# Kernel optimization log

Measured on AMD Instinct MI355X. Metric: run time of the kernel, lower is better.

The kernel has to match this reference:

```python
import math
import jax
import jax.numpy as jnp
from jax import lax
import numpy as np

D_MODEL = 1024
BATCH = 4
SEQ = 4096
DEPTH = 2
DEC_BATCH = 128
DEC_SEQ = 1
PAST_LEN = 8192

GDN_HEADS = 4
GDN_DK = 128
GDN_DV = 128
GDN_CHUNK = 64
CONV_W = 4
LRU_WIDTH = 512
LRU_BLOCKS = 8
LRU_BW = LRU_WIDTH // LRU_BLOCKS
LRU_C = 8.0
SWA_HEADS = 16
SWA_KV_HEADS = 4
SWA_HEAD_DIM = 64
SWA_GROUP = SWA_HEADS // SWA_KV_HEADS
WINDOW = 128
REL_BUCKETS = 32
REL_MAX_DIST = 128
PEER_HEADS = 8
PEER_N_KEYS = 128
PEER_N_EXPERTS = PEER_N_KEYS ** 2
PEER_D_QUERY = 256
PEER_D_SUB = PEER_D_QUERY // 2
PEER_TOPK = 16
PEER_BLOCK = 128
DN_ALPHA = (2 * DEPTH) ** 0.25
DN_BETA = (8 * DEPTH) ** -0.25
LN_EPS = 1e-5
N_AB = (DEPTH + 1) // 2
N_C = DEPTH // 2
GDN_QK_W = GDN_HEADS * GDN_DK
GDN_V_W = GDN_HEADS * GDN_DV
GDN_CONV_CH = 2 * GDN_QK_W + GDN_V_W
AB_IN_COLS = GDN_CONV_CH + GDN_V_W + 2 * GDN_HEADS + 2 * LRU_WIDTH
AB_MIX_W = GDN_V_W + LRU_WIDTH
SWA_Q_W = SWA_HEADS * SWA_HEAD_DIM
SWA_KV_W = SWA_KV_HEADS * SWA_HEAD_DIM
C_IN_COLS = SWA_Q_W + 2 * SWA_KV_W


F32 = jnp.float32


def layer_norm(x, g, b):
    xf = x.astype(F32)
    mu = xf.mean(-1, keepdims=True)
    var = jnp.square(xf - mu).mean(-1, keepdims=True)
    return ((xf - mu) * lax.rsqrt(var + LN_EPS) * g + b).astype(x.dtype)


def causal_conv(x, w, buf, bias=None):
    xp = jnp.concatenate([buf.astype(x.dtype), x], axis=1)
    t_len = x.shape[1]
    y = sum(xp[:, i:i + t_len] * w[i] for i in range(CONV_W))
    if bias is not None:
        y = y + bias
    return y, xp[:, -(CONV_W - 1):]


def l2_normalize(x):
    return x * lax.rsqrt(jnp.sum(x * x, axis=-1, keepdims=True) + 1e-6)


def gated_delta_rule(q, k, v, g, beta, s0):
    bsz, t_len, n_h, _ = q.shape
    n_chunks = -(-t_len // GDN_CHUNK)
    pad = n_chunks * GDN_CHUNK - t_len

    def chunks(t):
        t = jnp.pad(t, [(0, 0), (0, pad)] + [(0, 0)] * (t.ndim - 2))
        t = t.reshape((bsz, n_chunks, GDN_CHUNK) + t.shape[2:])
        return jnp.moveaxis(t, 3, 1)

    q, k, v, g, beta = (chunks(t) for t in (q, k, v, g, beta))
    idx = jnp.arange(GDN_CHUNK)
    incl = idx[:, None] >= idx[None, :]
    strict = idx[:, None] > idx[None, :]
    gc = jnp.cumsum(g, axis=-1)
    decay = jnp.exp(jnp.where(incl, gc[..., :, None] - gc[..., None, :], -jnp.inf))
    kb = k * beta[..., None]
    lower = jnp.where(strict, jnp.einsum('bhncd,bhnsd->bhncs', kb, k) * decay, 0.0)
    rhs = jnp.concatenate([v * beta[..., None], kb * jnp.exp(gc)[..., None]], axis=-1)
    sol = lax.linalg.triangular_solve(lower, rhs, left_side=True, lower=True, unit_diagonal=True)
    u, w = sol[..., :GDN_DV], sol[..., GDN_DV:]
    qk = jnp.einsum('bhncd,bhnsd->bhncs', q, k) * decay

    def step(s, inp):
        q_c, k_c, u_c, w_c, gc_c, qk_c = inp
        v_new = u_c - jnp.einsum('bhcd,bhde->bhce', w_c, s)
        o = (jnp.einsum('bhcd,bhde->bhce', q_c * jnp.exp(gc_c)[..., None], s)
             + jnp.einsum('bhcs,bhse->bhce', qk_c, v_new))
        g_last = gc_c[..., -1:]
        s = (s * jnp.exp(g_last)[..., None]
             + jnp.einsum('bhcd,bhce->bhde', k_c * jnp.exp(g_last - gc_c)[..., None], v_new))
        return s, o

    xs = tuple(jnp.moveaxis(t, 2, 0) for t in (q, k, u, w, gc, qk))
    s_last, o = lax.scan(step, s0, xs)
    o = jnp.moveaxis(o, 0, 2).reshape(bsz, n_h, n_chunks * GDN_CHUNK, GDN_DV)[:, :, :t_len]
    return jnp.moveaxis(o, 1, 2), s_last


def _lru_combine(e1, e2):
    return e1[0] * e2[0], e2[0] * e1[1] + e2[1]


def rg_lru(x, h0, w_r, b_r, w_i, b_i, lam):
    bsz, t_len, _ = x.shape
    xf = x.astype(F32)
    xb = xf.reshape(bsz, t_len, LRU_BLOCKS, LRU_BW)
    r = jax.nn.sigmoid(jnp.einsum('btnc,ncd->btnd', xb, w_r).reshape(bsz, t_len, LRU_WIDTH) + b_r)
    i = jax.nn.sigmoid(jnp.einsum('btnc,ncd->btnd', xb, w_i).reshape(bsz, t_len, LRU_WIDTH) + b_i)
    log_a = -LRU_C * r * jax.nn.softplus(-lam.astype(F32))
    a = jnp.exp(log_a)
    b = jnp.sqrt(-jnp.expm1(2.0 * log_a)) * (i * xf)
    b = b.at[:, 0].add(a[:, 0] * h0.astype(F32))
    _, h = lax.associative_scan(_lru_combine, (a, b), axis=1)
    return h, h[:, -1]


def ab_mixer(x, s0, gdn_buf, h0, lru_buf, w_in, gdn_conv_w, gdn_a_log, gdn_dt_bias, gdn_norm_w,
             lru_conv_w, lru_conv_b, lru_w_r, lru_b_r, lru_w_i, lru_b_i, lru_lam, w_out):
    bsz, t_len, _ = x.shape
    proj = x @ w_in
    splits = np.cumsum([GDN_CONV_CH, GDN_V_W, GDN_HEADS, GDN_HEADS, LRU_WIDTH]).tolist()
    qkv, z, a_raw, b_raw, xr, gate = jnp.split(proj, splits, axis=-1)
    qkv, gdn_buf_new = causal_conv(qkv, gdn_conv_w, gdn_buf)
    qkv = jax.nn.silu(qkv).astype(F32)
    q, k, v = jnp.split(qkv, [GDN_QK_W, 2 * GDN_QK_W], axis=-1)
    q = l2_normalize(q.reshape(bsz, t_len, GDN_HEADS, GDN_DK)) * (GDN_DK ** -0.5)
    k = l2_normalize(k.reshape(bsz, t_len, GDN_HEADS, GDN_DK))
    v = v.reshape(bsz, t_len, GDN_HEADS, GDN_DV)
    beta = jax.nn.sigmoid(b_raw.astype(F32))
    g = -jnp.exp(gdn_a_log.astype(F32)) * jax.nn.softplus(a_raw.astype(F32) + gdn_dt_bias)
    o, s_new = gated_delta_rule(q, k, v, g, beta, s0.astype(F32))
    o = o * lax.rsqrt(jnp.mean(o * o, axis=-1, keepdims=True) + 1e-6) * gdn_norm_w
    o = o * jax.nn.silu(z.astype(F32).reshape(bsz, t_len, GDN_HEADS, GDN_DV))
    o_a = o.reshape(bsz, t_len, GDN_V_W).astype(x.dtype)
    xr, lru_buf_new = causal_conv(xr, lru_conv_w, lru_buf, lru_conv_b)
    h, h_last = rg_lru(xr, h0, lru_w_r, lru_b_r, lru_w_i, lru_b_i, lru_lam)
    o_b = (jax.nn.gelu(gate.astype(F32)) * h).astype(x.dtype)
    y = jnp.concatenate([o_a, o_b], axis=-1) @ w_out
    return y, s_new, gdn_buf_new, h_last, lru_buf_new


def t5_bucket(rel):
    n = jnp.maximum(rel, 0)
    exact = REL_BUCKETS // 2
    nf = jnp.maximum(n, 1).astype(F32)
    large = exact + (jnp.log(nf / exact) / math.log(REL_MAX_DIST / exact)
                     * (REL_BUCKETS - exact)).astype(jnp.int32)
    return jnp.where(n < exact, n, jnp.minimum(large, REL_BUCKETS - 1))


def swa_project(x, w_in, b_in):
    bsz, t_len, _ = x.shape
    proj = x @ w_in + b_in
    q, k, v = jnp.split(proj, [SWA_Q_W, SWA_Q_W + SWA_KV_W], axis=-1)
    return (q.reshape(bsz, t_len, SWA_KV_HEADS, SWA_GROUP, SWA_HEAD_DIM),
            k.reshape(bsz, t_len, SWA_KV_HEADS, SWA_HEAD_DIM),
            v.reshape(bsz, t_len, SWA_KV_HEADS, SWA_HEAD_DIM))


def banded_attention(q, k, v, qpos, kpos, rel_bias, sinks):
    n_blk, n_q = qpos.shape
    n_k = kpos.shape[1]
    rel = qpos[:, :, None] - kpos[:, None, :]
    mask = (rel >= 0) & (rel < WINDOW) & (kpos[:, None, :] >= 0)
    bias = rel_bias.astype(F32)[t5_bucket(rel)]
    bias = bias.reshape(n_blk, n_q, n_k, SWA_KV_HEADS, SWA_GROUP).transpose(0, 3, 4, 1, 2)
    logits = (jnp.einsum('bnqhgd,bnkhd->bnhgqk', q.astype(F32), k.astype(F32)) * (SWA_HEAD_DIM ** -0.5)
              + bias[None])
    logits = jnp.where(mask[None, :, None, None], logits, -jnp.inf)
    sink = sinks.astype(F32).reshape(SWA_KV_HEADS, SWA_GROUP)[None, None, :, :, None, None]
    m = jnp.maximum(logits.max(-1, keepdims=True), sink)
    p = jnp.exp(logits - m)
    probs = p / (p.sum(-1, keepdims=True) + jnp.exp(sink - m))
    return jnp.einsum('bnhgqk,bnkhd->bnqhgd', probs, v.astype(F32))


def swa_prompt(x, w_in, b_in, sinks, w_out, b_out, rel_bias):
    bsz, t_len, _ = x.shape
    q, k, v = swa_project(x, w_in, b_in)
    n_blk = t_len // WINDOW

    def key_blocks(t):
        tp = jnp.concatenate([jnp.zeros_like(t[:, :WINDOW]), t], axis=1)
        prev = tp[:, :t_len].reshape((bsz, n_blk, WINDOW) + t.shape[2:])
        cur = tp[:, WINDOW:].reshape((bsz, n_blk, WINDOW) + t.shape[2:])
        return jnp.concatenate([prev, cur], axis=2)

    base = jnp.arange(n_blk)[:, None] * WINDOW
    qpos = base + jnp.arange(WINDOW)[None, :]
    kpos = base - WINDOW + jnp.arange(2 * WINDOW)[None, :]
    qb = q.reshape(bsz, n_blk, WINDOW, SWA_KV_HEADS, SWA_GROUP, SWA_HEAD_DIM)
    o = banded_attention(qb, key_blocks(k), key_blocks(v), qpos, kpos, rel_bias, sinks)
    y = o.reshape(bsz, t_len, SWA_Q_W).astype(x.dtype) @ w_out + b_out
    return y, k[:, -WINDOW:], v[:, -WINDOW:]


def swa_sample(x, k_buf, v_buf, w_in, b_in, sinks, w_out, b_out, rel_bias):
    bsz, t_len, _ = x.shape
    q, k, v = swa_project(x, w_in, b_in)
    wb = k_buf.shape[1]
    kc = jnp.concatenate([k_buf.astype(k.dtype), k], axis=1)
    vc = jnp.concatenate([v_buf.astype(v.dtype), v], axis=1)
    qpos = (PAST_LEN + jnp.arange(t_len))[None, :]
    kpos = (PAST_LEN - wb + jnp.arange(wb + t_len))[None, :]
    o = banded_attention(q[:, None], kc[:, None], vc[:, None], qpos, kpos, rel_bias, sinks)[:, 0]
    y = o.reshape(bsz, t_len, SWA_Q_W).astype(x.dtype) @ w_out + b_out
    return y, kc[:, -wb:], vc[:, -wb:]


def peer(x, w_q, sub_keys, u_tab, v_tab):
    shp = x.shape
    t = x.reshape(-1, D_MODEL)
    n_tok = t.shape[0]
    n_blocks = -(-n_tok // PEER_BLOCK)
    t = jnp.pad(t, ((0, n_blocks * PEER_BLOCK - n_tok), (0, 0)))
# ... rest of the reference not shown
```

## Files before the change

### kernel.hip

```cpp
#include <hip/hip_runtime.h>
#include <hip/hip_cooperative_groups.h>
#include <cstdio>
#include <cstdint>
namespace cg = cooperative_groups;

namespace pg8 {
#define PG8_LAS __attribute__((address_space(3)))
typedef unsigned short bf16_t;
typedef short bf16x8 __attribute__((ext_vector_type(8)));
typedef float f32x4 __attribute__((ext_vector_type(4)));
typedef unsigned u32x4 __attribute__((ext_vector_type(4)));
constexpr int BM = 256, BK = 64, HALF = 128, HTB = HALF * BK * 2  , STAGE_BYTES = 8 * HTB, NXCD = 8, WGM = 8;

__host__ __device__ __forceinline__ int lds_byte(int r, int c) { const int st = (r >> 4) * 2 + (c >> 5), rr = r & 15, cc = c & 31, ob = rr * 64 + cc * 2; return st * 1024 + (ob ^ (((ob >> 9) & 1) << 5)); }
__host__ __device__ __forceinline__ void stage_rc(int b, int& R, int& C) { const int st = b / 1024, sb = b % 1024, swz = sb ^ (((sb >> 9) & 1) << 5); R = (st >> 1) * 16 + swz / 64; C = (st & 1) * 32 + (swz % 64) / 2; }
__host__ __device__ __forceinline__ int perm32(int rho) { const int n = rho >> 4, i = rho & 15; return 8 * (i >> 2) + 4 * n + (i & 3); }

struct Unit { int pm, pn; };
struct Gemm { const bf16_t* A; const bf16_t* Bt; int M, N, K; };

struct StaticOrder {
    int nM, nN, nwg, G, c;
    __host__ __device__ void init(int M, int N, int G_, int c_) { nM = M / BM; nN = N / BM; nwg = nM * nN; G = G_; c = c_; }
    __host__ __device__ bool next(int i, Unit& u) const {
// ... 1276 lines not shown
        for (int ii = 0; ii < 8; ++ii) {
            const int i = i0 + ii;
            float xt[6], s[6];
#pragma unroll
            for (int c = 0; c < 6; ++c) xt[c] = bf2f(xraw[ii][c]);
#pragma unroll
            for (int c = 0; c < 6; ++c) { const float y_ = cw[0][c] * xw[0][c] + cw[1][c] * xw[1][c] + cw[2][c] * xw[2][c] + cw[3][c] * xt[c]; s[c] = y_ * __frcp_rn(1.0f + __expf(-y_)); }
            const float qs = rsqrtf(wave_sum(s[0] * s[0] + s[1] * s[1]) + 1e-6f) * 0.08838834764831845f;
            const float ks = rsqrtf(wave_sum(s[2] * s[2] + s[3] * s[3]) + 1e-6f);
            Qb[i * 136 + lane] = (bf16)f2bf(s[0] * qs); Qb[i * 136 + 64 + lane] = (bf16)f2bf(s[1] * qs);
            Kb[i * 136 + lane] = (bf16)f2bf(s[2] * ks); Kb[i * 136 + 64 + lane] = (bf16)f2bf(s[3] * ks);
            Vb[i * 136 + lane] = (bf16)f2bf(s[4]);      Vb[i * 136 + 64 + lane] = (bf16)f2bf(s[5]);
            if (n == 63 && i >= 61) {
#pragma unroll
                for (int c = 0; c < 6; ++c) p_gdn_conv[((size_t)b * 3 + (i - 61)) * 1536 + cols[c]] = xt[c];
            }
#pragma unroll
            for (int c = 0; c < 6; ++c) { xw[0][c] = xw[1][c]; xw[1][c] = xw[2][c]; xw[2][c] = xt[c]; }
        }
    }
    __syncthreads();
    {
        const int mi = wave >> 1;
        bf16x8_t aK[4], aQ[4];
#pragma unroll
        for (int ks = 0; ks < 4; ++ks) { aK[ks] = *(const bf16x8_t*)(Kb + (mi * 16 + fr) * 136 + ks * 32 + 8 * fq); aQ[ks] = *(const bf16x8_t*)(Qb + (mi * 16 + fr) * 136 + ks * 32 + 8 * fq); }
#pragma unroll
        for (int nn = 0; nn < 2; ++nn) {
            const int nj = (wave & 1) * 2 + nn;
            f32x4 accK = (f32x4){0.f, 0.f, 0.f, 0.f}, accQ = accK;
#pragma unroll
            for (int ks = 0; ks < 4; ++ks) { const bf16x8_t bk = *(const bf16x8_t*)(Kb + (nj * 16 + fr) * 136 + ks * 32 + 8 * fq); accK = mfma16(aK[ks], bk, accK); accQ = mfma16(aQ[ks], bk, accQ); }
            const int j = nj * 16 + fr; const float gj = gcs[j];
#pragma unroll
            for (int r = 0; r < 4; ++r) {
                const int i = mi * 16 + 4 * fq + r;
                const float dec = i >= j ? expf(gcs[i] - gj) : 0.f;
                Ls[j * 68 + i] = i > j ? bets[i] * accK[r] * dec : 0.f;
                QKs[i * 72 + j] = (bf16)f2bf(i >= j ? accQ[r] * dec : 0.f);
            }
        }
    }
    __syncthreads();
    if (wave < 4) {
        float x[64];
        const bool isu = tid < 128; const int c = isu ? tid : tid - 128;
        const LAS unsigned char* l3 = (const LAS unsigned char*)lds;
        unsigned so = (isu ? GP_VB : GP_KB) + c * 2, ro = GP_SC + (isu ? 64 * 4 : 256 * 4), lo = GP_LS;
        asm volatile("" : "+v"(so), "+v"(ro), "+v"(lo));
#pragma unroll
        for (int i = 0; i < 64; ++i) x[i] = *(const LAS float*)(l3 + ro + 4 * i) * bf2f(*(const LAS bf16*)(l3 + so + i * 272));
#pragma unroll
        for (int j = 0; j < 63; ++j) {
#pragma unroll
            for (int i4 = (j + 1) / 4; i4 < 16; ++i4) {
                const f32x4 l4 = *(const LAS f32x4*)(l3 + lo + j * 272 + i4 * 16);
                if (i4 * 4 + 0 > j) x[i4 * 4 + 0] -= l4.x * x[j];
                if (i4 * 4 + 1 > j) x[i4 * 4 + 1] -= l4.y * x[j];
                if (i4 * 4 + 2 > j) x[i4 * 4 + 2] -= l4.z * x[j];
                if (i4 * 4 + 3 > j) x[i4 * 4 + 3] -= l4.w * x[j];
            }
        }
        if (isu) {
            bf16* dst = cb.UT + (size_t)un * 8192 + ((c >> 4) * 4 * 64 + (c & 15)) * 4;
#pragma unroll
            for (int m4 = 0; m4 < 16; ++m4) { v2u o; o.x = pk2(x[m4 * 4 + 0], x[m4 * 4 + 1]); o.y = pk2(x[m4 * 4 + 2], x[m4 * 4 + 3]); *(v2u*)(dst + ((m4 >> 2) * 64 + (m4 & 3) * 16) * 4) = o; }
        } else {
#pragma unroll
            for (int i = 0; i < 64; ++i) Ws[i * 136 + c] = (bf16)f2bf(x[i]);
        }
    } else {
        const int t2 = tid - 256;
#pragma unroll
        for (int k = 0; k < 4; ++k) {
            const int ci = t2 + 256 * k, i = ((ci >> 8) << 4) | (ci & 15), d0 = (((ci >> 6) & 3) * 4 + ((ci >> 4) & 3)) * 8; const float e = egcs[i];
            const v4u q = *(const v4u*)(Qb + i * 136 + d0);
            v4u o; o.x = pk2(bflo(q.x) * e, bfhi(q.x) * e); o.y = pk2(bflo(q.y) * e, bfhi(q.y) * e); o.z = pk2(bflo(q.z) * e, bfhi(q.z) * e); o.w = pk2(bflo(q.w) * e, bfhi(q.w) * e);
            *(v4u*)(cb.QG + (size_t)un * 8192 + ci * 8) = o;
        }
#pragma unroll
        for (int k = 0; k < 4; ++k) {
            const int ci = t2 + 256 * k, d = ((ci >> 7) << 4) | (ci & 15), i0 = (((ci >> 6) & 1) * 4 + ((ci >> 4) & 3)) * 8;
            float v[8];
#pragma unroll
            for (int q = 0; q < 8; ++q) v[q] = bf2f(Kb[(i0 + q) * 136 + d]) * ekds[i0 + q];
            v4u o; o.x = pk2(v[0], v[1]); o.y = pk2(v[2], v[3]); o.z = pk2(v[4], v[5]); o.w = pk2(v[6], v[7]);
            *(v4u*)(cb.KDT + (size_t)un * 8192 + ci * 8) = o;
        }
#pragma unroll
        for (int k = 0; k < 2; ++k) {
            const int ci = t2 + 256 * k, i = ((ci >> 7) << 4) | (ci & 15), j0 = (((ci >> 6) & 1) * 4 + ((ci >> 4) & 3)) * 8;
            *(v4u*)(cb.QK + (size_t)un * 4096 + ci * 8) = *(const v4u*)(QKs + i * 72 + j0);
        }
        { const int rb = (un & 511) * 32 + (wave - 4) * 8;
          if (un < 512) table_rows_convert<false>(cj.u0, cj.tab, cj.tsc, rb, rb + 8, 0, 1, lane);
          else table_rows_convert<true>(cj.v0, cj.tab + (size_t)16384 * D, cj.tsc + 16384, rb, rb + 8, 0, 1, lane); }
    }
    __syncthreads();
#pragma unroll
    for (int k = 0; k < 2; ++k) {
        const int ci = tid + 512 * k, i = ((ci >> 8) << 4) | (ci & 15), d0 = (((ci >> 6) & 3) * 4 + ((ci >> 4) & 3)) * 8;
        *(v4u*)(cb.W + (size_t)un * 8192 + ci * 8) = *(const v4u*)(Ws + i * 136 + d0);
    }
    __syncthreads();
}

constexpr int GS_ST = 0, GS_VNT = 2 * 32 * 136 * 2, GS_END = GS_VNT + 32 * 72 * 2;
template <int N0, int N1>
__device__ __forceinline__ void gdn_seq(const GdnChunkBufs& cb, float* __restrict__ O, float* __restrict__ Sout, int b, int h, int sl, unsigned char* lds, f32x4 (&accS)[2], int& cur) {
    int tid = threadIdx.x; asm volatile("" : "+v"(tid));
    const int lane = tid & 63, wave = __builtin_amdgcn_readfirstlane(tid >> 6), fr = lane & 15, fq = lane >> 4;
    const int mi = wave >> 1, nj = wave & 1;
    bf16* St = (bf16*)(lds + GS_ST); bf16* VnT = (bf16*)(lds + GS_VNT);
// ... 80 lines not shown
    const float cw0 = conv_w[c], cw1 = conv_w[512 + c], cw2 = conv_w[1024 + c], cw3 = conv_w[1536 + c], cb_ = conv_b[c];
    const float br = b_r[c], bi = b_i[c], spl = -8.0f * softplusf_(-lam[c]);
    float x0 = (n * 64 - 3 >= 0) ? bf2f(PROJ[(size_t)(t0 - 3) * ABN + C_XR + c]) : 0.f;
    float x1 = (n * 64 - 2 >= 0) ? bf2f(PROJ[(size_t)(t0 - 2) * ABN + C_XR + c]) : 0.f;
    float x2 = (n * 64 - 1 >= 0) ? bf2f(PROJ[(size_t)(t0 - 1) * ABN + C_XR + c]) : 0.f;
    float hloc = 0.f, ploc = 1.f;
    bf16 xa[16], xb[16];
#pragma unroll
    for (int k = 0; k < 16; ++k) xa[k] = PROJ[(size_t)(t0 + k) * ABN + C_XR + c];
#pragma unroll 1
    for (int ib = 0; ib < 64; ib += 16) {
      if (ib + 16 < 64) {
#pragma unroll
        for (int k = 0; k < 16; ++k) xb[k] = PROJ[(size_t)(t0 + ib + 16 + k) * ABN + C_XR + c];
      }
#pragma unroll
      for (int k = 0; k < 16; ++k) {
        const int i = ib + k;
        const float xt = bf2f(xa[k]);
        const float xr = cb_ + cw0 * x0 + cw1 * x1 + cw2 * x2 + cw3 * xt;
        f32x2_t ga = (f32x2_t){br, bi}, gb = (f32x2_t){0.f, 0.f};
#pragma unroll
        for (int cc = 0; cc < 64; cc += 2) {
            const float xa_ = __uint_as_float(__builtin_amdgcn_readlane(__float_as_uint(xr), cc)), xb_ = __uint_as_float(__builtin_amdgcn_readlane(__float_as_uint(xr), cc + 1));
            ga += (f32x2_t){xa_, xa_} * (f32x2_t){wr[cc], wi[cc]}; gb += (f32x2_t){xb_, xb_} * (f32x2_t){wr[cc + 1], wi[cc + 1]};
        }
        ga += gb;
        const float r = __frcp_rn(1.0f + __expf(-ga.x)), ii = __frcp_rn(1.0f + __expf(-ga.y));
        const float a = __expf(spl * r), bb = __fsqrt_rn(fmaxf(1.0f - a * a, 0.f)) * (ii * xr);
        hloc = a * hloc + bb; ploc *= a;
        H[(size_t)(t0 + i) * 512 + c] = hloc; P[(size_t)(t0 + i) * 512 + c] = ploc;
        if (n == 63 && i >= 61) p_lru_conv[((size_t)b * 3 + (i - 61)) * 512 + c] = xt;
        x0 = x1; x1 = x2; x2 = xt;
      }
#pragma unroll
      for (int k = 0; k < 16; ++k) xa[k] = xb[k];
    }
    Hend[(size_t)ub * 512 + c] = hloc; Pend[(size_t)ub * 512 + c] = ploc;
}
constexpr int LR_XR = 64 * 68 * 4;
__device__ __forceinline__ void lru_prep_unit2(const bf16* __restrict__ PROJ, const float* __restrict__ conv_w, const float* __restrict__ conv_b,
                                               const bf16* __restrict__ WRT, const bf16* __restrict__ WIT  , const float* __restrict__ b_r, const float* __restrict__ b_i, const float* __restrict__ lam,
                                               float* __restrict__ H, float* __restrict__ P, float* __restrict__ Hend, float* __restrict__ Pend, float* __restrict__ p_lru_conv, int ub, unsigned char* lds) {
    int tid = threadIdx.x; asm volatile("" : "+v"(tid));
    const int lane = tid & 63, wave = __builtin_amdgcn_readfirstlane(tid >> 6), fr = lane & 15, fq = lane >> 4;
    const int n = ub & 63, b = ub >> 6, t0 = b * SEQ + n * 64;
    float* XR = (float*)(lds + wave * LR_XR);
    {
        const int c = wave * 64 + lane;
        const float cw0 = conv_w[c], cw1 = conv_w[512 + c], cw2 = conv_w[1024 + c], cw3 = conv_w[1536 + c], cb_ = conv_b[c];
        float x0 = (n * 64 - 3 >= 0) ? bf2f(PROJ[(size_t)(t0 - 3) * ABN + C_XR + c]) : 0.f;
        float x1 = (n * 64 - 2 >= 0) ? bf2f(PROJ[(size_t)(t0 - 2) * ABN + C_XR + c]) : 0.f;
        float x2 = (n * 64 - 1 >= 0) ? bf2f(PROJ[(size_t)(t0 - 1) * ABN + C_XR + c]) : 0.f;
#pragma unroll 1
        for (int ib = 0; ib < 64; ib += 16) {
            bf16 xa[16];
#pragma unroll
            for (int k = 0; k < 16; ++k) xa[k] = PROJ[(size_t)(t0 + ib + k) * ABN + C_XR + c];
#pragma unroll
            for (int k = 0; k < 16; ++k) {
                const int i = ib + k; const float xt = bf2f(xa[k]);
                XR[i * 68 + lane] = cb_ + cw0 * x0 + cw1 * x1 + cw2 * x2 + cw3 * xt;
                if (n == 63 && i >= 61) p_lru_conv[((size_t)b * 3 + (i - 61)) * 512 + c] = xt;
                x0 = x1; x1 = x2; x2 = xt;
            }
        }
    }
    asm volatile("s_waitcnt lgkmcnt(0)" ::: "memory");
    bf16x8_t bR[4][2], bI[4][2];
#pragma unroll
    for (int nt = 0; nt < 4; ++nt)
#pragma unroll
        for (int ks = 0; ks < 2; ++ks) {
            bR[nt][ks] = *(const bf16x8_t*)(WRT + ((size_t)wave * 64 + nt * 16 + fr) * 64 + ks * 32 + 8 * fq);
            bI[nt][ks] = *(const bf16x8_t*)(WIT + ((size_t)wave * 64 + nt * 16 + fr) * 64 + ks * 32 + 8 * fq);
        }
    float brv[4], biv[4], splv[4];
#pragma unroll
    for (int nt = 0; nt < 4; ++nt) { const int c = wave * 64 + nt * 16 + fr; brv[nt] = b_r[c]; biv[nt] = b_i[c]; splv[nt] = -8.0f * softplusf_(-lam[c]); }
    float hin[4], pin[4];
#pragma unroll
    for (int nt = 0; nt < 4; ++nt) { hin[nt] = 0.f; pin[nt] = 1.f; }
#pragma unroll 1
    for (int mt = 0; mt < 4; ++mt) {
        bf16x8_t aX[2];
#pragma unroll
        for (int ks = 0; ks < 2; ++ks) {
            const f32x4 lo = *(const f32x4*)(XR + (mt * 16 + fr) * 68 + ks * 32 + 8 * fq), hi = *(const f32x4*)(XR + (mt * 16 + fr) * 68 + ks * 32 + 8 * fq + 4);
            v4u w; w.x = pk2(lo.x, lo.y); w.y = pk2(lo.z, lo.w); w.z = pk2(hi.x, hi.y); w.w = pk2(hi.z, hi.w);
            aX[ks] = __builtin_bit_cast(bf16x8_t, w);
        }
#pragma unroll
        for (int nt = 0; nt < 4; ++nt) {
            f32x4 aR = (f32x4){0.f, 0.f, 0.f, 0.f}, aI = aR;
            aR = mfma16(aX[0], bR[nt][0], aR); aR = mfma16(aX[1], bR[nt][1], aR);
            aI = mfma16(aX[0], bI[nt][0], aI); aI = mfma16(aX[1], bI[nt][1], aI);
            float av[4], bv[4];
#pragma unroll
            for (int r = 0; r < 4; ++r) {
                const float rg = __frcp_rn(1.0f + __expf(-(aR[r] + brv[nt]))), ig = __frcp_rn(1.0f + __expf(-(aI[r] + biv[nt])));
                const float a = __expf(splv[nt] * rg);
                av[r] = a; bv[r] = __fsqrt_rn(fmaxf(1.0f - a * a, 0.f)) * (ig * XR[(mt * 16 + 4 * fq + r) * 68 + nt * 16 + fr]);
            }
            float PA[4], PB[4];
            PA[0] = av[0]; PB[0] = bv[0];
#pragma unroll
            for (int r = 1; r < 4; ++r) { PA[r] = av[r] * PA[r - 1]; PB[r] = av[r] * PB[r - 1] + bv[r]; }
            float GA = PA[3], GB = PB[3];
            { const float pa = __shfl_up(GA, 16), pb = __shfl_up(GB, 16); if (fq >= 1) { GB = GA * pb + GB; GA = GA * pa; } }
            { const float pa = __shfl_up(GA, 32), pb = __shfl_up(GB, 32); if (fq >= 2) { GB = GA * pb + GB; GA = GA * pa; } }
            float EA = __shfl_up(GA, 16), EB = __shfl_up(GB, 16);
            if (fq == 0) { EA = 1.f; EB = 0.f; }
            const float h0 = EA * hin[nt] + EB, p0 = pin[nt] * EA;
#pragma unroll
            for (int r = 0; r < 4; ++r) {
                const size_t o = (size_t)(t0 + mt * 16 + 4 * fq + r) * 512 + wave * 64 + nt * 16 + fr;
                H[o] = PA[r] * h0 + PB[r]; P[o] = p0 * PA[r];
            }
// ... 216 lines not shown
        if (kpos >= 0) { const bf16* src = PCb + (size_t)(tb + kpos) * CN + kvh * 64 + part * 8; kv = *(const v4u*)(src + 1024); vv = *(const v4u*)(src + 1280); }
        *(v4u*)(Ks + row * 72 + part * 8) = kv;
        bf16* vd = Vt + (part * 8) * 200 + row;
        vd[0 * 200] = (bf16)(vv.x & 0xffffu); vd[1 * 200] = (bf16)(vv.x >> 16); vd[2 * 200] = (bf16)(vv.y & 0xffffu); vd[3 * 200] = (bf16)(vv.y >> 16);
        vd[4 * 200] = (bf16)(vv.z & 0xffffu); vd[5 * 200] = (bf16)(vv.z >> 16); vd[6 * 200] = (bf16)(vv.w & 0xffffu); vd[7 * 200] = (bf16)(vv.w >> 16);
    }
#pragma unroll
    for (int k = 0; k < 2; ++k) { const int idx = tid + 512 * k, g_ = idx >> 8, rel = (idx & 255) - 64;
        Bt[idx] = (rel >= 0 && rel < 128) ? rel_bias[t5_bucket(rel) * 16 + kvh * 4 + g_] * 1.4426950408889634f : -INFINITY; }
    __syncthreads();
    if (wave & 1) attn_core<32>(PCb, sinks, ATT, kvh, q0, tb, wave, lane, fr, fq, Ks, Vt, Bt, Pw);
    else attn_core<0>(PCb, sinks, ATT, kvh, q0, tb, wave, lane, fr, fq, Ks, Vt, Bt, Pw);
    __syncthreads();
}

__device__ __forceinline__ void swa_attn_sample(const bf16* __restrict__ PCb, const float* __restrict__ cache_k, const float* __restrict__ cache_v,
                                                const float* __restrict__ rel_bias, const float* __restrict__ sinks, bf16* __restrict__ ATT, int gw, int lane) {
    const int sb = gw >> 4, h = gw & 15, kvh = h >> 2, t = NP + sb;
    const bf16* qrow = PCb + (size_t)t * CN + h * 64;
    float lg[2];
#pragma unroll
    for (int rr = 0; rr < 2; ++rr) {
        const int r = lane + 64 * rr;
        float dot = 0.f;
        if (r == 0) {
            const bf16* krow = PCb + (size_t)t * CN + 1024 + kvh * 64;
            for (int d = 0; d < 64; ++d) dot += bf2f(qrow[d]) * bf2f(krow[d]);
        } else {
            const float* krow = cache_k + (((size_t)sb * 128 + (128 - r)) * 4 + kvh) * 64;
#pragma unroll
            for (int d4 = 0; d4 < 16; ++d4) { const float4 kv = *(const float4*)(krow + d4 * 4);
                dot += bf2f(qrow[d4 * 4]) * kv.x + bf2f(qrow[d4 * 4 + 1]) * kv.y + bf2f(qrow[d4 * 4 + 2]) * kv.z + bf2f(qrow[d4 * 4 + 3]) * kv.w; }
        }
        lg[rr] = dot * 0.125f + rel_bias[t5_bucket(r) * 16 + h];
    }
    const float sink = sinks[h];
    const float m = fmaxf(wave_max(fmaxf(lg[0], lg[1])), sink);
    float p[2] = {expf(lg[0] - m), expf(lg[1] - m)};
    const float inv = 1.0f / (wave_sum(p[0] + p[1]) + expf(sink - m));
    float o = 0.f;
#pragma unroll
    for (int rr = 0; rr < 2; ++rr)
#pragma unroll 1
        for (int lb = 0; lb < 64; lb += 16) {
            float vv[16];
#pragma unroll
            for (int k = 0; k < 16; ++k) { const int r = lb + k + 64 * rr;
                vv[k] = (r == 0) ? bf2f(PCb[(size_t)t * CN + 1280 + kvh * 64 + lane]) : cache_v[(((size_t)sb * 128 + (128 - r)) * 4 + kvh) * 64 + lane]; }
#pragma unroll
            for (int k = 0; k < 16; ++k) o += __shfl(p[rr], lb + k) * vv[k];
        }
    ATT[(size_t)t * D + h * 64 + lane] = (bf16)f2bf(o * inv);
}
__device__ __forceinline__ void swa_kv_out3(const bf16* __restrict__ PCb, const float* __restrict__ cache_k, const float* __restrict__ cache_v,
                                            float* __restrict__ pk, float* __restrict__ pv, float* __restrict__ sk, float* __restrict__ sv, int item) {
    int tid = threadIdx.x; asm volatile("" : "+v"(tid));
    if (item < 256) {
        const int sb = item >> 1, isv = item & 1;
        const f32x4* src = (const f32x4*)((isv ? cache_v : cache_k) + ((size_t)sb * 128 + 1) * 256);
        f32x4* dst = (f32x4*)((isv ? sv : sk) + (size_t)sb * 128 * 256);
#pragma unroll 4
        for (int i = tid; i < 127 * 64; i += NTH) dst[i] = src[i];
        if (tid < 32) {
            const v4u w = *(const v4u*)(PCb + (size_t)(NP + sb) * CN + 1024 + isv * 256 + tid * 8);
            f32x4* d = dst + 127 * 64 + tid * 2;
            d[0] = (f32x4){bflo(w.x), bfhi(w.x), bflo(w.y), bfhi(w.y)}; d[1] = (f32x4){bflo(w.z), bfhi(w.z), bflo(w.w), bfhi(w.w)};
        }
    } else {
        const int b = item - 256;
#pragma unroll 4
        for (int e = tid; e < 128 * 64; e += NTH) {
            const int row = e >> 6, part = e & 63;
            const v4u w = *(const v4u*)(PCb + (size_t)(b * SEQ + SEQ - 128 + row) * CN + 1024 + part * 8);
            f32x4* d = (f32x4*)((part < 32 ? pk : pv) + ((size_t)b * 128 + row) * 256 + (part & 31) * 8);
            d[0] = (f32x4){bflo(w.x), bfhi(w.x), bflo(w.y), bfhi(w.y)}; d[1] = (f32x4){bflo(w.z), bfhi(w.z), bflo(w.w), bfhi(w.w)};
        }
    }
}


constexpr int PC_STRIDE = 1040, PC_RED = 80 * PC_STRIDE;
template <class StoreF>
__device__ __forceinline__ void gemm_piece80(const bf16* __restrict__ arows, const bf16* __restrict__ brows, unsigned char* lds, const StoreF& store) {
    int tid = threadIdx.x; asm volatile("" : "+v"(tid));
    const int lane = tid & 63, wave = __builtin_amdgcn_readfirstlane(tid >> 6), fr = lane & 15, fq = lane >> 4;
    const int rsel = tid >> 6, ch = tid & 63, nt = wave & 3, kq = wave >> 2;
    v4u st[2][10];
#pragma unroll
    for (int h = 0; h < 2; ++h)
#pragma unroll
        for (int r = 0; r < 10; ++r) {
            const bf16* src = (r < 2 ? arows + (size_t)(r * 8 + rsel) * D : brows + (size_t)(r * 8 + rsel - 16) * D) + h * 512 + ch * 8;
            st[h][r] = *(const v4u*)src;
        }
    f32x4 acc = (f32x4){0.f, 0.f, 0.f, 0.f};
#pragma unroll
    for (int h = 0; h < 2; ++h) {
        if (h) __syncthreads();
#pragma unroll
        for (int r = 0; r < 10; ++r) *(v4u*)(lds + (r * 8 + rsel) * PC_STRIDE + ch * 16) = st[h][r];
        __syncthreads();
#pragma unroll
        for (int ks = 0; ks < 8; ++ks) {
            const bf16x8_t a = *(const bf16x8_t*)(lds + fr * PC_STRIDE + (kq * 256 + ks * 32 + 8 * fq) * 2);
            const bf16x8_t b = *(const bf16x8_t*)(lds + (16 + nt * 16 + fr) * PC_STRIDE + (kq * 256 + ks * 32 + 8 * fq) * 2);
            acc = mfma16(a, b, acc);
        }
    }
    f32x4* part = (f32x4*)(lds + PC_RED);
    if (kq == 1) part[nt * 64 + lane] = acc;
    __syncthreads();
    if (kq == 0) { acc = acc + part[nt * 64 + lane]; store(acc, nt, fr, fq); }
}
__device__ __forceinline__ void sample_gemm_piece(const bf16* __restrict__ A, const bf16* __restrict__ Bt, const float* __restrict__ bias, bf16* __restrict__ O, int ldc, int p, unsigned char* lds) {
    const int mt = p & 7, cb = p >> 3;
// ... 146 lines not shown
            f32x4 v4_[4][4];
#pragma unroll
            for (int i = 0; i < 4; ++i)
#pragma unroll
                for (int j = 0; j < 4; ++j) v4_[i][j] = ((const f32x4*)(x_prompt + (size_t)(gw + (kb + i) * 2048) * D))[lane + 64 * j];
#pragma unroll
            for (int i = 0; i < 4; ++i)
#pragma unroll
                for (int j = 0; j < 4; ++j) { v2u o; o.x = pk2(v4_[i][j].x, v4_[i][j].y); o.y = pk2(v4_[i][j].z, v4_[i][j].w); ((v2u*)(ABUF + (size_t)(gw + (kb + i) * 2048) * D))[lane + 64 * j] = o; }
        }
        for (int m = NP + gw; m < MP + (ABNP - 97 * 32); m += NGW) {
            if (m < MP) row_to_bf16(m < NP ? x_prompt + (size_t)m * D : (m < NT ? x_sample + (size_t)(m - NP) * D : nullptr), ABUF + (size_t)m * D, lane);
            else row_to_bf16(nullptr, WAB_T + (size_t)(97 * 32 + (m - MP)) * D, lane);
        }
    }
    GRID_BAR();
    if (ma.out == nullptr) grid.sync();
    GEMM_PHASE(EpiStoreBf16, ABUF, WAB_T, ABNP, PROJ, ABN, nullptr, NT, ABN);
    GRID_BAR();
    ConvJob cjob; cjob.u0 = peer_u; cjob.v0 = peer_v; cjob.tab = TAB8; cjob.tsc = TSC;
    constexpr int NSPLIT = 32, A_LRU = 4 * NSPLIT, A_GDN = 16 * NSPLIT, B_LRU = 4 * (64 - NSPLIT), B_GDN = 16 * (64 - NSPLIT);
    { AbPrepArgs pa;
      pa.PROJ = PROJ; pa.st_gdn_conv = state_gdn_conv; pa.st_lru_conv = state_lru_conv;
      pa.gdn_conv_w = gdn_conv_w; pa.a_log = gdn_a_log; pa.dt_bias = gdn_dt_bias;
      pa.lru_conv_w = lru_conv_w; pa.lru_conv_b = lru_conv_b; pa.w_r = lru_w_r; pa.b_r = lru_b_r; pa.w_i = lru_w_i; pa.b_i = lru_b_i; pa.lam = lru_lam;
      pa.QKV = R_Q; pa.G = R_G; pa.BETA = R_BETA; pa.LA = R_A; pa.LB = R_B;
      pa.p_gdn_conv = o_p_gdn_conv; pa.p_lru_conv = o_p_lru_conv; pa.s_gdn_conv = o_s_gdn_conv; pa.s_lru_conv = o_s_lru_conv;
      for (int v = b0; v < A_LRU + NS + A_GDN; v += nb) {
          if (v < A_LRU) { lru_prep_unit2(PROJ, lru_conv_w, lru_conv_b, WRT, WIT, lru_b_r, lru_b_i, lru_lam, R_B, R_A, HEND, PEND, o_p_lru_conv, (v / NSPLIT) * 64 + (v % NSPLIT), lds); PHASE_END; }
          else if (v < A_LRU + NS) { ab_prep(pa, NP + (v - A_LRU), smem); PHASE_END; }
          else { const int i = v - A_LRU - NS, h_ = i & 3, n_ = (i >> 2) % NSPLIT, b_ = (i >> 2) / NSPLIT;
                 gdn_prep_unit(PROJ, gdn_conv_w, gdn_a_log, gdn_dt_bias, cbuf, o_p_gdn_conv, (b_ * 64 + n_) * 4 + h_, lds, cjob); }
      } }
    GRID_BAR();
    f32x4 seqS[2]; int seqcur = 0;
    const int seq_p = (b0 & 7) + 8 * (b0 >> 5), seq_s = (b0 >> 3) & 3;
    if (b0 < 64) {
        gdn_seq<0, NSPLIT>(cbuf, R_O, o_p_gdn, seq_p >> 2, seq_p & 3, seq_s, lds, seqS, seqcur);
        table_rows_convert<false>(peer_u + (size_t)16384 * D, TAB8 + (size_t)2 * 16384 * D, TSC + 2 * 16384, 0, 16384, b0 * NWAVES + wave, 64 * NWAVES, lane);
    }
    else for (int v = b0 - 64; v < B_LRU + B_GDN; v += nb - 64) {
        if (v < B_LRU) { lru_prep_unit2(PROJ, lru_conv_w, lru_conv_b, WRT, WIT, lru_b_r, lru_b_i, lru_lam, R_B, R_A, HEND, PEND, o_p_lru_conv, (v / (64 - NSPLIT)) * 64 + NSPLIT + (v % (64 - NSPLIT)), lds); PHASE_END; }
        else { const int i = v - B_LRU, h_ = i & 3, n_ = NSPLIT + (i >> 2) % (64 - NSPLIT), b_ = (i >> 2) / (64 - NSPLIT);
               gdn_prep_unit(PROJ, gdn_conv_w, gdn_a_log, gdn_dt_bias, cbuf, o_p_gdn_conv, (b_ * 64 + n_) * 4 + h_, lds, cjob); }
    }
    GRID_BAR();
    if (b0 < 64) gdn_seq<NSPLIT, 64>(cbuf, R_O, o_p_gdn, seq_p >> 2, seq_p & 3, seq_s, lds, seqS, seqcur);
    else if (b0 < 68) lru_carry(HEND, PEND, CIN, o_p_lru, b0 - 64);
    else {
        for (int v = (b0 - 68) * NWAVES + wave; v < NS * 4 * 8; v += (nb - 68) * NWAVES) gdn_step_sample_w(R_Q, R_G, R_BETA, state_gdn, R_O, o_s_gdn, v, lane);
        for (int v = b0 - 68; v < 128; v += nb - 68) lru_scan(R_A, R_B, state_lru, o_s_lru, NP, 1, NS, v);
        const int gw2 = (b0 - 68) * NWAVES + wave, NGW2 = (nb - 68) * NWAVES;
        for (int m = gw2; m < 512; m += NGW2) row_to_bf16(peer_keys + (size_t)m * D, KEYSB + (size_t)m * D, lane);
        {
            constexpr int I_OUT = 16 * 32, I_Q = 16 * 64, I_INC = 16 * 48;
            float* scr = smem + wave * 4096;
            for (int it = gw2; it < I_OUT + 2 * I_Q + I_INC + I_OUT; it += NGW2) {
                int r = it;
                if (r < I_OUT) { p0_transpose_item(w_out_ab, D, D, WOUT_T, scr, r, lane); continue; } r -= I_OUT;
                if (r < I_Q) { p0_transpose_item(peer_w_q, D, 2048, WQ0_T, scr, r, lane); continue; } r -= I_Q;
                if (r < I_Q) { p0_transpose_item(peer_w_q + (size_t)D * 2048, D, 2048, WQ1_T, scr, r, lane); continue; } r -= I_Q;
                if (r < I_INC) { p0_transpose_item(w_in_c, D, CN, WINC_T, scr, r, lane); continue; } r -= I_INC;
                p0_transpose_item(w_out_c, D, D, WOUTC_T, scr, r, lane);
            }
        }
        table_rows_convert<true>(peer_v + (size_t)16384 * D, TAB8 + (size_t)3 * 16384 * D, TSC + 3 * 16384, 0, 16384, gw2, NGW2, lane);
    }
    GRID_BAR();
    PHASE_LOOP(NT / 8) { ab_mix_w(PROJ, R_O, R_B, R_A, CIN, gdn_norm_w, ABUF, vb * 8 + wave, lane); }
    GRID_BAR();
    GEMM_PHASE_SPLIT(ABUF, WOUT_T, D, Yb, (const float*)nullptr);
    GRID_BAR();
    PHASE_LOOP(NT / 8) { const int t = vb * 8 + wave;
        ln_res_w<false>(t < NP ? x_prompt + (size_t)t * D : x_sample + (size_t)(t - NP) * D, Yb + (size_t)t * D, ln_mix_g, ln_mix_b, ABUF + (size_t)t * D, lane); }
    GRID_BAR();
    GEMM_PHASE_SPLIT(ABUF, WQ0_T, 2048, Qb, (const float*)nullptr);
    GRID_BAR();
    { bf16x8_t tq_[4]; if (b0 < (NT / 64) * 8) peer_topk_ldq(tq_, Qb, b0 >> 3, b0 & 7, tid);
      if ((nb & 7) == 0) { peer_topk_stage_keys(KEYSB, b0 & 7, lds); PHASE_LOOP((NT / 64) * 8) { peer_topk4(Qb, R_EXP, R_GATE, vb >> 3, vb & 7, lds, tq_, vb + nb < (NT / 64) * 8 ? (vb + nb) >> 3 : -1); } }
      else PHASE_LOOP((NT / 64) * 8) { peer_topk_stage_keys(KEYSB, vb & 7, lds); peer_topk_ldq(tq_, Qb, vb >> 3, vb & 7, tid); peer_topk4(Qb, R_EXP, R_GATE, vb >> 3, vb & 7, lds, tq_, -1); } }
    GRID_BAR();
    asm volatile("" : "+v"(tid)); lane = tid & 63;
    { const int x = b0 & 7, tg0 = b0 >> 3, tgstep = nb >> 3, nit = (NT / 8 - tg0 + tgstep - 1) / tgstep;
      peer_u_loop(ABUF, R_EXP, TAB8 + (size_t)x * 16384 * 128, PD + (size_t)x * NT * 128, x, tg0, tgstep, nit, wave, lane); }
    GRID_BAR();
    PHASE_LOOP(NT / 8) { const int t = vb * 8 + wave; peer_xk(R_EXP + (size_t)t * 128, R_GATE + (size_t)t * 128, PD + (size_t)t * 128, TSC, TSC + 16384, lane); }
    GRID_BAR();
    { const int x = b0 & 7, tg0 = b0 >> 3, tgstep = nb >> 3, nit = (NT / 8 - tg0 + tgstep - 1) / tgstep;
      peer_v_loop(R_EXP, R_GATE, TAB8 + (size_t)16384 * D + (size_t)x * 16384 * 128, OUTS, x, tg0, tgstep, nit, wave, lane); }
    GRID_BAR();
    PHASE_LOOP(NT / 8) { const int t = vb * 8 + wave; peer_xc(ABUF + (size_t)t * D, OUTS + (size_t)t * D, ln_ffn_g, ln_ffn_b, nullptr, ABUF + (size_t)t * D, nullptr, lane); }
    GRID_BAR();

    GEMM_PHASE(EpiStoreBf16, ABUF, WINC_T, CN, PCb, CN, b_in_c, NT, CN);
    GRID_BAR();
    PHASE_LOOP(1024 + 256 + 260) {
        if (vb < 1024) attn_unit(PCb, rel_bias, swa_sinks, ATTB, vb, lds);
        else if (vb < 1280) swa_attn_sample(PCb, cache_k, cache_v, rel_bias, swa_sinks, ATTB, (vb - 1024) * 8 + wave, lane);
        else swa_kv_out3(PCb, cache_k, cache_v, o_p_k, o_p_v, o_s_k, o_s_v, vb - 1280);
    }
    GRID_BAR();
    GEMM_PHASE_SPLIT(ATTB, WOUTC_T, D, Yb, b_out_c);
    GRID_BAR();
    PHASE_LOOP(NT / 8) { const int t = vb * 8 + wave;
        ln_res_w<true>(ABUF + (size_t)t * D, Yb + (size_t)t * D, ln_mix_g + D, ln_mix_b + D, ABUF + (size_t)t * D, lane); }
    GRID_BAR();
// ... 44 lines not shown
```

Before: 1.701 ms.

## Pack triangular solve FMAs, fully unroll LRU conv loads, move SWA cache shift earlier

Three separate changes. The delta-rule forward substitution now uses paired 2-wide FMAs against a pre-negated pivot, which can map to packed FP32 math. The RG-LRU conv prep issues all 64 row loads at once instead of in batches of 16, which raises register pressure. The bulk 127-row SWA sample-cache shift is taken out of the later kv-output phase and run earlier on the spare blocks of the GDN/LRU sequential phase, so it overlaps other work.

```diff
diff --git a/kernel.hip b/kernel.hip
--- a/kernel.hip
+++ b/kernel.hip
@@ -1352,13 +1352,16 @@
         for (int i = 0; i < 64; ++i) x[i] = *(const LAS float*)(l3 + ro + 4 * i) * bf2f(*(const LAS bf16*)(l3 + so + i * 272));
 #pragma unroll
         for (int j = 0; j < 63; ++j) {
+            const float nxj = -x[j]; const f32x2c_t nx2 = (f32x2c_t){nxj, nxj};
 #pragma unroll
             for (int i4 = (j + 1) / 4; i4 < 16; ++i4) {
                 const f32x4 l4 = *(const LAS f32x4*)(l3 + lo + j * 272 + i4 * 16);
-                if (i4 * 4 + 0 > j) x[i4 * 4 + 0] -= l4.x * x[j];
-                if (i4 * 4 + 1 > j) x[i4 * 4 + 1] -= l4.y * x[j];
-                if (i4 * 4 + 2 > j) x[i4 * 4 + 2] -= l4.z * x[j];
-                if (i4 * 4 + 3 > j) x[i4 * 4 + 3] -= l4.w * x[j];
+#pragma unroll
+                for (int hp = 0; hp < 2; ++hp) {
+                    const int i0 = i4 * 4 + 2 * hp; const float la = hp ? l4.z : l4.x, lb = hp ? l4.w : l4.y;
+                    if (i0 > j) { const f32x2c_t r = __builtin_elementwise_fma((f32x2c_t){la, lb}, nx2, (f32x2c_t){x[i0], x[i0 + 1]}); x[i0] = r.x; x[i0 + 1] = r.y; }
+                    else if (i0 + 1 > j) x[i0 + 1] = fmaf(lb, nxj, x[i0 + 1]);
+                }
             }
         }
         if (isu) {
@@ -1545,18 +1548,15 @@
         float x0 = (n * 64 - 3 >= 0) ? bf2f(PROJ[(size_t)(t0 - 3) * ABN + C_XR + c]) : 0.f;
         float x1 = (n * 64 - 2 >= 0) ? bf2f(PROJ[(size_t)(t0 - 2) * ABN + C_XR + c]) : 0.f;
         float x2 = (n * 64 - 1 >= 0) ? bf2f(PROJ[(size_t)(t0 - 1) * ABN + C_XR + c]) : 0.f;
-#pragma unroll 1
-        for (int ib = 0; ib < 64; ib += 16) {
-            bf16 xa[16];
-#pragma unroll
-            for (int k = 0; k < 16; ++k) xa[k] = PROJ[(size_t)(t0 + ib + k) * ABN + C_XR + c];
-#pragma unroll
-            for (int k = 0; k < 16; ++k) {
-                const int i = ib + k; const float xt = bf2f(xa[k]);
-                XR[i * 68 + lane] = cb_ + cw0 * x0 + cw1 * x1 + cw2 * x2 + cw3 * xt;
-                if (n == 63 && i >= 61) p_lru_conv[((size_t)b * 3 + (i - 61)) * 512 + c] = xt;
-                x0 = x1; x1 = x2; x2 = xt;
-            }
+        bf16 xa[64];
+#pragma unroll
+        for (int k = 0; k < 64; ++k) xa[k] = PROJ[(size_t)(t0 + k) * ABN + C_XR + c];
+#pragma unroll
+        for (int i = 0; i < 64; ++i) {
+            const float xt = bf2f(xa[i]);
+            XR[i * 68 + lane] = cb_ + cw0 * x0 + cw1 * x1 + cw2 * x2 + cw3 * xt;
+            if (n == 63 && i >= 61) p_lru_conv[((size_t)b * 3 + (i - 61)) * 512 + c] = xt;
+            x0 = x1; x1 = x2; x2 = xt;
         }
     }
     asm volatile("s_waitcnt lgkmcnt(0)" ::: "memory");
@@ -1879,6 +1879,17 @@
         }
     ATT[(size_t)t * D + h * 64 + lane] = (bf16)f2bf(o * inv);
 }
+__device__ __forceinline__ void swa_cache_shift(const float* __restrict__ cache_k, const float* __restrict__ cache_v, float* __restrict__ sk, float* __restrict__ sv, int item) {
+    int tid = threadIdx.x; asm volatile("" : "+v"(tid));
+    const int sb = item >> 1, isv = item & 1;
+    const f32x4* src = (const f32x4*)((isv ? cache_v : cache_k) + ((size_t)sb * 128 + 1) * 256);
+    f32x4* dst = (f32x4*)((isv ? sv : sk) + (size_t)sb * 128 * 256);
+    f32x4 v[16];
+#pragma unroll
+    for (int k = 0; k < 16; ++k) { const int i = tid + NTH * k; if (i < 127 * 64) v[k] = src[i]; }
+#pragma unroll
+    for (int k = 0; k < 16; ++k) { const int i = tid + NTH * k; if (i < 127 * 64) dst[i] = v[k]; }
+}
 __device__ __forceinline__ void swa_kv_out3(const bf16* __restrict__ PCb, const float* __restrict__ cache_k, const float* __restrict__ cache_v,
                                             float* __restrict__ pk, float* __restrict__ pv, float* __restrict__ sk, float* __restrict__ sv, int item) {
     int tid = threadIdx.x; asm volatile("" : "+v"(tid));
@@ -1886,8 +1897,7 @@
         const int sb = item >> 1, isv = item & 1;
         const f32x4* src = (const f32x4*)((isv ? cache_v : cache_k) + ((size_t)sb * 128 + 1) * 256);
         f32x4* dst = (f32x4*)((isv ? sv : sk) + (size_t)sb * 128 * 256);
-#pragma unroll 4
-        for (int i = tid; i < 127 * 64; i += NTH) dst[i] = src[i];
+        (void)src;
         if (tid < 32) {
             const v4u w = *(const v4u*)(PCb + (size_t)(NP + sb) * CN + 1024 + isv * 256 + tid * 8);
             f32x4* d = dst + 127 * 64 + tid * 2;
@@ -2140,6 +2150,7 @@
         for (int v = b0 - 68; v < 128; v += nb - 68) lru_scan(R_A, R_B, state_lru, o_s_lru, NP, 1, NS, v);
         const int gw2 = (b0 - 68) * NWAVES + wave, NGW2 = (nb - 68) * NWAVES;
         for (int m = gw2; m < 512; m += NGW2) row_to_bf16(peer_keys + (size_t)m * D, KEYSB + (size_t)m * D, lane);
+        for (int v = b0 - 68; v < 256; v += nb - 68) swa_cache_shift(cache_k, cache_v, o_s_k, o_s_v, v);
         {
             constexpr int I_OUT = 16 * 32, I_Q = 16 * 64, I_INC = 16 * 48;
             float* scr = smem + wave * 4096;
```

Result: no change. 1.698 ms, median of 2 (-0.2%).
